# Optimization experiments

Hardware: AMD Instinct MI355X
Metric: run time of the kernel (lower is better)

Reference implementation:

```python
import math
import jax
import jax.numpy as jnp
from jax import lax

D_MODEL = 1024
BATCH = 2
SEQ = 16384
DEPTH = 2

GRID_W = 64
CTX_LEN = 256
N_MOD = 9
D_FF = 2816
RMS_EPS = 1e-6
LN_EPS = 1e-5
F32 = jnp.float32
NEG_INF = -1e30

GLA_HEADS = 4
GLA_DK = 32
GLA_DV = 64
GLA_RANK = 16
GLA_GATE_TAU = 16.0
GLA_CHUNK = 64

NA_HEADS = 4
NA_DIM = 64
NA_ROWS = 8
NA_COLS = 16

DIFF_HEADS = 4
DIFF_DK = 32
DIFF_DV = 64
Q_BLOCK = 128
ROPE_BASE = 10000.0

CONV_CH = 256
CONV_K = 31

D_MIX = GLA_HEADS * GLA_DV + NA_HEADS * NA_DIM + DIFF_HEADS * DIFF_DV + CONV_CH
PROJ_SIZES = (GLA_HEADS * GLA_DK, GLA_HEADS * GLA_DK, GLA_HEADS * GLA_DV, GLA_HEADS * GLA_DV, GLA_RANK, GLA_RANK,
              NA_HEADS * NA_DIM, NA_HEADS * NA_DIM, NA_HEADS * NA_DIM,
              DIFF_HEADS * 2 * DIFF_DK, DIFF_HEADS * 2 * DIFF_DK, DIFF_HEADS * DIFF_DV,
              2 * CONV_CH)
D_PROJ = sum(PROJ_SIZES)


def rms_norm(x, w):
    xf = x.astype(F32)
    y = xf * lax.rsqrt(jnp.mean(xf * xf, axis=-1, keepdims=True) + RMS_EPS)
    return (y * w.astype(F32)).astype(x.dtype)


def layer_norm(x, g, b):
    xf = x.astype(F32)
    mu = jnp.mean(xf, axis=-1, keepdims=True)
    xc = xf - mu
    var = jnp.mean(xc * xc, axis=-1, keepdims=True)
    return (xc * lax.rsqrt(var + LN_EPS) * g.astype(F32) + b.astype(F32)).astype(x.dtype)


def modulate(x, shift, scale):
    return x * (1.0 + scale) + shift


def swiglu(h, w13, w2):
    a, u = jnp.split(h @ w13, 2, axis=-1)
    return (jax.nn.silu(a) * u) @ w2


def split_projection(z):
    offsets, acc = [], 0
    for s in PROJ_SIZES[:-1]:
        acc += s
        offsets.append(acc)
    return jnp.split(z, offsets, axis=-1)


def axial_rope_tables(seq, dim):
    t = jnp.arange(seq)
    row = (t // GRID_W).astype(F32)
    col = (t % GRID_W).astype(F32)
    half = dim // 2
    inv = 1.0 / (ROPE_BASE ** (jnp.arange(0, half, 2, dtype=F32) / half))
    ang_r = row[:, None] * inv
    ang_c = col[:, None] * inv
    ang = jnp.concatenate([ang_r, ang_r, ang_c, ang_c], axis=-1)
    return jnp.cos(ang), jnp.sin(ang)


def apply_rope(x, cos, sin):
    half = x.shape[-1] // 2

    def rot(u):
        u1, u2 = jnp.split(u, 2, axis=-1)
        return jnp.concatenate([-u2, u1], axis=-1)

    rotated = jnp.concatenate([rot(x[..., :half]), rot(x[..., half:])], axis=-1)
    cos = cos[None, :, None, :].astype(x.dtype)
    sin = sin[None, :, None, :].astype(x.dtype)
    return x * cos + rotated * sin


def softmax_attention(q, k, v):
    s = jnp.einsum('bqhd,bkhd->bhqk', q, k).astype(F32) * (q.shape[-1] ** -0.5)
    p = jax.nn.softmax(s, axis=-1).astype(v.dtype)
    return jnp.einsum('bhqk,bkhd->bqhd', p, v)


def gla_chunked(q, k, v, lg, s0):
    b_, l_, h_, dk = q.shape
    dv = v.shape[-1]
    n = l_ // GLA_CHUNK
    q, k, lg = [t.reshape(b_, n, GLA_CHUNK, h_, dk) for t in (q, k, lg)]
    v = v.reshape(b_, n, GLA_CHUNK, h_, dv)
    bcum = jnp.cumsum(lg, axis=2)
    blast = bcum[:, :, -1]
    q_in = q * jnp.exp(bcum)
    k_in = k * jnp.exp(-bcum)
    causal = jnp.tril(jnp.ones((GLA_CHUNK, GLA_CHUNK), dtype=bool))
    a = jnp.where(causal, jnp.einsum('bnihd,bnjhd->bnhij', q_in, k_in), 0.0)
    o_intra = jnp.einsum('bnhij,bnjhv->bnihv', a, v)
    k_out = k * jnp.exp(blast[:, :, None] - bcum)
    u = jnp.einsum('bnjhd,bnjhv->bnhdv', k_out, v)
    decay = jnp.exp(blast)

    def step(s, inp):
        dc, uc = inp
        return dc[..., None] * s + uc, s

    s_fin, s_prev = lax.scan(step, s0, (jnp.moveaxis(decay, 1, 0), jnp.moveaxis(u, 1, 0)))
    s_prev = jnp.moveaxis(s_prev, 0, 1)
    o_inter = jnp.einsum('bnihd,bnhdv->bnihv', q_in, s_prev)
    return (o_intra + o_inter).reshape(b_, l_, h_, dv), s_fin


def gla_final_state(k, v, lg):
    bcum = jnp.cumsum(lg, axis=1)
    kk = k * jnp.exp(bcum[:, -1:] - bcum)
    return jnp.einsum('blhd,blhv->bhdv', kk, v)


def gla_output(o, g, norm_w):
    b_, l_ = o.shape[:2]
    return rms_norm(o, norm_w).reshape(b_, l_, GLA_HEADS * GLA_DV) * jax.nn.silu(g)


def gla_group(px, pc, wa_f, ba_f, wa_b, ba_b, norm_w, ctx_out):
    def prep(p):
        q, k, v, g, a_f, a_b = p
        b_, l_ = q.shape[:2]
        q = q.reshape(b_, l_, GLA_HEADS, GLA_DK) * (GLA_DK ** -0.5)
        k = k.reshape(b_, l_, GLA_HEADS, GLA_DK)
        v = v.reshape(b_, l_, GLA_HEADS, GLA_DV)
        lg_f = (jax.nn.log_sigmoid(a_f @ wa_f + ba_f) / GLA_GATE_TAU).reshape(b_, l_, GLA_HEADS, GLA_DK)
        lg_b = (jax.nn.log_sigmoid(a_b @ wa_b + ba_b) / GLA_GATE_TAU).reshape(b_, l_, GLA_HEADS, GLA_DK)
        return q, k, v, g, lg_f, lg_b

    def flip(t):
        return jnp.flip(t, axis=1)

    qx, kx, vx, gx, fx, bx = prep(px)
    qc, kc, vc, gc, fc, bc = prep(pc)
    if ctx_out:
        zero = jnp.zeros((qc.shape[0], GLA_HEADS, GLA_DK, GLA_DV), qc.dtype)
        oc_f, sc_f = gla_chunked(qc, kc, vc, fc, zero)
        oc_b, sc_b = gla_chunked(flip(qc), flip(kc), flip(vc), flip(bc), zero)
        oc = gla_output(oc_f + flip(oc_b), gc, norm_w)
    else:
        sc_f = gla_final_state(kc, vc, fc)
        sc_b = gla_final_state(flip(kc), flip(vc), flip(bc))
        oc = None
    ox_f, _ = gla_chunked(qx, kx, vx, fx, sc_f)
    ox_b, _ = gla_chunked(flip(qx), flip(kx), flip(vx), flip(bx), sc_b)
    return gla_output(ox_f + flip(ox_b), gx, norm_w), oc


def neighborhood_attention(q, k, v, kc, vc, rpb, rows):
    b_, l_, h_, d = q.shape
    wr = min(NA_ROWS, rows)
    r = jnp.arange(rows)
    row_start = jnp.clip(r - wr // 2, 0, rows - wr)
    row_idx = row_start[:, None] + jnp.arange(wr)
    qg = q.reshape(b_, rows, GRID_W, h_, d) * (d ** -0.5)
    kg = k.reshape(b_, rows, GRID_W, h_, d)[:, row_idx]
    vg = v.reshape(b_, rows, GRID_W, h_, d)[:, row_idx]
    col = jnp.arange(GRID_W)
    col_start = jnp.clip(col - NA_COLS // 2, 0, GRID_W - NA_COLS)
    in_win = (col[None, :] >= col_start[:, None]) & (col[None, :] < col_start[:, None] + NA_COLS)
    row_off = row_idx - r[:, None] + (NA_ROWS - 1)
    col_off = jnp.clip(col[None, :] - col[:, None] + (NA_COLS - 1), 0, 2 * NA_COLS - 2)
    bias = rpb[:, row_off][..., col_off]
    bias = jnp.transpose(bias, (1, 0, 3, 2, 4)).astype(F32)
    s_win = jnp.einsum('brqhd,brikhd->brhqik', qg, kg).astype(F32) + bias
    s_win = jnp.where(in_win[:, None, :], s_win, NEG_INF)
    s_ctx = jnp.einsum('brqhd,bchd->brhqc', qg, kc).astype(F32)
    nwin = wr * GRID_W
    s = jnp.concatenate([s_win.reshape(b_, rows, h_, GRID_W, nwin), s_ctx], axis=-1)
    p = jax.nn.softmax(s, axis=-1).astype(v.dtype)
    p_win = p[..., :nwin].reshape(b_, rows, h_, GRID_W, wr, GRID_W)
    out = (jnp.einsum('brhqik,brikhd->brqhd', p_win, vg)
           + jnp.einsum('brhqc,bchd->brqhd', p[..., nwin:], vc))
    return out.reshape(b_, l_, h_ * d)


def na_group(px, pc, rpb, rows, ctx_out):
    def heads(p):
        b_, l_ = p[0].shape[:2]
        return [t.reshape(b_, l_, NA_HEADS, NA_DIM) for t in p]

    q, k, v = heads(px)
    qc, kc, vc = heads(pc)
    ox = neighborhood_attention(q, k, v, kc, vc, rpb, rows)
    if not ctx_out:
        return ox, None
    oc = softmax_attention(qc, kc, vc)
    return ox, oc.reshape(oc.shape[0], oc.shape[1], NA_HEADS * NA_DIM)


def diff_softmax_pair(q1, q2, k1, k2, v, lam):
    scale = DIFF_DK ** -0.5
    s1 = jnp.einsum('bqhd,bkhd->bhqk', q1, k1).astype(F32) * scale
    s2 = jnp.einsum('bqhd,bkhd->bhqk', q2, k2).astype(F32) * scale
    p = jax.nn.softmax(s1, axis=-1) - lam * jax.nn.softmax(s2, axis=-1)
    return jnp.einsum('bhqk,bkhd->bqhd', p.astype(v.dtype), v)


def diff_output(o, norm_w, lambda_init):
    b_, l_ = o.shape[:2]
    return (rms_norm(o, norm_w) * (1.0 - lambda_init)).reshape(b_, l_, DIFF_HEADS * DIFF_DV)


def diff_group(px, pc, lq1, lk1, lq2, lk2, norm_w, lambda_init, cos, sin, ctx_out):
    def heads(p):
        q, k, v = p
        b_, l_ = q.shape[:2]
        q = q.reshape(b_, l_, DIFF_HEADS, 2, DIFF_DK)
        k = k.reshape(b_, l_, DIFF_HEADS, 2, DIFF_DK)
        return q[..., 0, :], q[..., 1, :], k[..., 0, :], k[..., 1, :], v.reshape(b_, l_, DIFF_HEADS, DIFF_DV)

    q1, q2, k1, k2, v = heads(px)
    q1, q2, k1, k2 = [apply_rope(t, cos, sin) for t in (q1, q2, k1, k2)]
    q1c, q2c, k1c, k2c, vc = heads(pc)
    lam = (jnp.exp(jnp.sum(lq1.astype(F32) * lk1.astype(F32)))
           - jnp.exp(jnp.sum(lq2.astype(F32) * lk2.astype(F32))) + lambda_init)
    k1a = jnp.concatenate([k1c, k1], axis=1)
    k2a = jnp.concatenate([k2c, k2], axis=1)
    va = jnp.concatenate([vc, v], axis=1)
    b_, l_ = q1.shape[:2]
    nb = l_ // Q_BLOCK

    def blocks(t):
        return jnp.swapaxes(t.reshape(b_, nb, Q_BLOCK, DIFF_HEADS, DIFF_DK), 0, 1)

    o = lax.map(lambda qs: diff_softmax_pair(qs[0], qs[1], k1a, k2a, va, lam), (blocks(q1), blocks(q2)))
    o = jnp.swapaxes(o, 0, 1).reshape(b_, l_, DIFF_HEADS, DIFF_DV)
    ox = diff_output(o, norm_w, lambda_init)
    if not ctx_out:
        return ox, None
    return ox, diff_output(diff_softmax_pair(q1c, q2c, k1c, k2c, vc, lam), norm_w, lambda_init)


def conformer_conv(z, dw, dw_b, ln_g, ln_b, pw, pw_b):
    a, gte = jnp.split(z, 2, axis=-1)
    u = a * jax.nn.sigmoid(gte)
    u = lax.conv_general_dilated(u, dw[:, None, :], window_strides=(1,),
                                 padding=[(CONV_K // 2, CONV_K // 2)],
                                 dimension_numbers=('NWC', 'WIO', 'NWC'),
                                 feature_group_count=CONV_CH) + dw_b
# ... rest of the reference not shown
```

## Files before the change

### kernel.hip

```cpp
#include <hip/hip_runtime.h>
#include <hip/hip_cooperative_groups.h>
#include <cstdio>
#include <cstdint>
namespace cg = cooperative_groups;
#define MK_PER_PHASE 0
namespace pg8 {
#define PG8_LAS __attribute__((address_space(3)))
typedef unsigned short bf16_t;
typedef short bf16x8 __attribute__((ext_vector_type(8)));
typedef float f32x4 __attribute__((ext_vector_type(4)));
typedef unsigned u32x4 __attribute__((ext_vector_type(4)));
constexpr int BM = 256, BK = 64, HALF = 128, HTB = HALF * BK * 2  , STAGE_BYTES = 8 * HTB, NXCD = 8, WGM = 8;

__host__ __device__ __forceinline__ int lds_byte(int r, int c) { const int st = (r >> 4) * 2 + (c >> 5), rr = r & 15, cc = c & 31, ob = rr * 64 + cc * 2; return st * 1024 + (ob ^ (((ob >> 9) & 1) << 5)); }
__host__ __device__ __forceinline__ void stage_rc(int b, int& R, int& C) { const int st = b / 1024, sb = b % 1024, swz = sb ^ (((sb >> 9) & 1) << 5); R = (st >> 1) * 16 + swz / 64; C = (st & 1) * 32 + (swz % 64) / 2; }
__host__ __device__ __forceinline__ int perm32(int rho) { const int n = rho >> 4, i = rho & 15; return 8 * (i >> 2) + 4 * n + (i & 3); }

struct Unit { int pm, pn; };
struct Gemm { const bf16_t* A; const bf16_t* Bt; int M, N, K; };

struct StaticOrder {
    int nM, nN, nwg, G, c;
    __host__ __device__ void init(int M, int N, int G_, int c_) { nM = M / BM; nN = N / BM; nwg = nM * nN; G = G_; c = c_; }
    __host__ __device__ bool next(int i, Unit& u) const {
// ... 156 lines not shown
__device__ __forceinline__ float bf2f(unsigned short h) { return __uint_as_float(((unsigned)h) << 16); }
__device__ __forceinline__ unsigned short f2bf(float f) { unsigned u = __float_as_uint(f); return (unsigned short)((u + 0x7fffu + ((u >> 16) & 1u)) >> 16); }
__device__ __forceinline__ unsigned pk2(float lo, float hi) { return (unsigned)f2bf(lo) | ((unsigned)f2bf(hi) << 16); }
__device__ __forceinline__ float wave_sum(float v) {
#pragma unroll
    for (int o = 1; o < 64; o <<= 1) v += __shfl_xor(v, o);
    return v;
}
__device__ __forceinline__ float silu_f(float x) { return x * __builtin_amdgcn_rcpf(1.0f + __expf(-x)); }
#define WAVE_SYNC() do { asm volatile("s_waitcnt lgkmcnt(0)" ::: "memory"); __builtin_amdgcn_wave_barrier(); } while (0)
__device__ __forceinline__ int row_of(int b, int c, int tk) { return (c < 4) ? (MX + b * CTXL + c * 64 + tk) : (b * SEQ + (c - 4) * 64 + tk); }
__device__ __forceinline__ float* hrow(const Args& a, int row) { return (row < MX) ? (a.out + (size_t)row * D) : ((float*)(a.ws + WS_HC) + (size_t)(row - MX) * D); }
__device__ __forceinline__ const float* modp(const Args& a, int layer, int g, int j) { return (const float*)(a.ws + WS_MOD) + ((size_t)(layer * 3 + g) * 9 + j) * D; }

struct EpiSwiglu {
    static constexpr bool PERM = true, AFTER_DRAIN = false;
    u16* O;
    __device__ __forceinline__ void operator()(const f32x4 (&acc)[2][2][4][2], const pg8::Unit& u, int wr, int wc, int fr, int fq) const {
        const int row0 = u.pm * 256 + wr * 64 + fr, col0 = u.pn * 128 + wc * 32 + 8 * fq;
#pragma unroll
        for (int ai = 0; ai < 2; ++ai)
#pragma unroll
            for (int m = 0; m < 4; ++m) {
                u16* rowp = O + (size_t)(row0 + ai * 128 + m * 16) * DFF + col0;
                const f32x4 a0 = acc[ai][0][m][0], a1 = acc[ai][0][m][1], u0 = acc[ai][1][m][0], u1 = acc[ai][1][m][1];
                float h[8];
#pragma unroll
                for (int e = 0; e < 4; ++e) { h[e] = silu_f(a0[e]) * u0[e]; h[4 + e] = silu_f(a1[e]) * u1[e]; }
                u32x4 w; w.x = pg8::cvt_pk_bf16(h[0], h[1]); w.y = pg8::cvt_pk_bf16(h[2], h[3]); w.z = pg8::cvt_pk_bf16(h[4], h[5]); w.w = pg8::cvt_pk_bf16(h[6], h[7]);
                *(u32x4*)rowp = w;
            }
    }
};
struct EpiResid {
    static constexpr bool PERM = false, AFTER_DRAIN = false;
    float* hx; float* hc; const float* gate0;
    float coef;
    __device__ __forceinline__ void operator()(const f32x4 (&acc)[2][2][4][2], const pg8::Unit& u, int wr, int wc, int fr, int fq) const {
        const int g = u.pm < 64 ? 0 : (u.pm < 128 ? 1 : 2);
        float* base = (u.pm < 128) ? (hx + (size_t)u.pm * 256 * D) : (hc + (size_t)(u.pm - 128) * 256 * D);
        const int row0 = wr * 64 + fr, col0 = u.pn * 256 + wc * 32 + 4 * fq;
        const float* gate = gate0 + (size_t)g * 9 * D;
        f32x4 gv[2][2];
#pragma unroll
        for (int bj = 0; bj < 2; ++bj)
#pragma unroll
            for (int n = 0; n < 2; ++n) gv[bj][n] = *(const f32x4*)(gate + col0 + bj * 128 + n * 16) * coef;
#pragma unroll
        for (int ai = 0; ai < 2; ++ai)
#pragma unroll
            for (int m = 0; m < 4; ++m) {
                float* rowp = base + (size_t)(row0 + ai * 128 + m * 16) * D + col0;
#pragma unroll
                for (int bj = 0; bj < 2; ++bj)
#pragma unroll
                    for (int n = 0; n < 2; ++n) { f32x4* p = (f32x4*)(rowp + bj * 128 + n * 16); *p = *p + gv[bj][n] * acc[ai][bj][m][n]; }
            }
    }
};
struct EpiProj {
    static constexpr bool PERM = true, AFTER_DRAIN = false;
    u16* O;
    __device__ __forceinline__ void operator()(const f32x4 (&acc)[2][2][4][2], const pg8::Unit& u, int wr, int wc, int fr, int fq) const {
        const int row0 = u.pm * 256 + wr * 64 + fr, col0 = u.pn * 256 + wc * 32 + 8 * fq;
#pragma unroll
        for (int ai = 0; ai < 2; ++ai)
#pragma unroll
            for (int m = 0; m < 4; ++m) {
                u16* rowp = O + (size_t)(row0 + ai * 128 + m * 16) * DPROJ;
#pragma unroll
                for (int bj = 0; bj < 2; ++bj) {
                    const int col = col0 + bj * 128;
                    if (col < DPROJ) {
                        const f32x4 v0 = acc[ai][bj][m][0], v1 = acc[ai][bj][m][1];
                        u32x4 w; w.x = pg8::cvt_pk_bf16(v0[0], v0[1]); w.y = pg8::cvt_pk_bf16(v0[2], v0[3]); w.z = pg8::cvt_pk_bf16(v1[0], v1[1]); w.w = pg8::cvt_pk_bf16(v1[2], v1[3]);
                        *(u32x4*)(rowp + col) = w;
                    }
                }
            }
    }
};

__device__ __forceinline__ void transpose_item(const float* W, int N, u16* WT, int K, int k0, int n0, int drow0, float* scr, int lane) {
#pragma unroll 8
    for (int i = 0; i < 32; ++i) { const int kk = 2 * i + (lane >> 5); scr[kk * 33 + (lane & 31)] = W[(size_t)(k0 + kk) * N + n0 + (lane & 31)]; }
    WAVE_SYNC();
    const int c = lane & 7;
#pragma unroll
    for (int j = 0; j < 4; ++j) {
        const int n = (lane >> 3) + 8 * j; const float* s = scr + (8 * c) * 33 + n;
        u32x4 o; o.x = pk2(s[0 * 33], s[1 * 33]); o.y = pk2(s[2 * 33], s[3 * 33]); o.z = pk2(s[4 * 33], s[5 * 33]); o.w = pk2(s[6 * 33], s[7 * 33]);
        *(u32x4*)(WT + (size_t)(drow0 + n) * K + k0 + 8 * c) = o;
    }
    WAVE_SYNC();
}

__device__ __forceinline__ void phase_prep(const Args& a, uchar* lds) {
    int tid = threadIdx.x; asm volatile("" : "+v"(tid)); const int lane = tid & 63, wave = tid >> 6, G = gridDim.x, bid = blockIdx.x;
    {
        float* sc = (float*)lds;
        float* red = sc + 3 * D;
        float* mod = (float*)(a.ws + WS_MOD);
        for (int i = tid; i < 3 * D; i += 512) { const int g = i >> 10, k = i & 1023; const float v = (g < 2) ? a.in[I_C][g * D + k] : a.in[I_CCTX][k]; sc[i] = silu_f(v); }
        __syncthreads();
        for (int u = bid; u < 2 * 144; u += G) {
            const int l = u / 144, cgp = u % 144, kc = tid >> 6, col = tid & 63;
            const float* w = a.in[I_ADAW] + ((size_t)l * D + kc * 128) * 9216 + cgp * 64 + col;
            float a0 = 0.f, a1 = 0.f, a2 = 0.f;
#pragma unroll 8
            for (int kk = 0; kk < 128; ++kk) { const float wv = w[(size_t)kk * 9216]; const int k = kc * 128 + kk; a0 += sc[k] * wv; a1 += sc[D + k] * wv; a2 += sc[2 * D + k] * wv; }
            red[(kc * 3 + 0) * 64 + col] = a0; red[(kc * 3 + 1) * 64 + col] = a1; red[(kc * 3 + 2) * 64 + col] = a2;
            __syncthreads();
            if (tid < 192) {
                const int g = tid >> 6, cc = tid & 63; float s = a.in[I_ADAB][l * 9216 + cgp * 64 + cc];
#pragma unroll
                for (int k8 = 0; k8 < 8; ++k8) s += red[(k8 * 3 + g) * 64 + cc];
                mod[(size_t)(l * 3 + g) * 9216 + cgp * 64 + cc] = s;
            }
            __syncthreads();
        }
        __syncthreads();
    }
    if (bid == 0) {
        float* tr = (float*)(a.ws + WS_MISC);
        for (int i = tid; i < 2560; i += 512) {
            const int j = i & 7; const int pos = (i < 2048) ? (i >> 3) : ((i - 2048) >> 3);
            const double inv = ((j & 1) ? 0.31622776601683794 : 1.0) * ((j >> 1) == 0 ? 1.0 : ((j >> 1) == 1 ? 0.1 : ((j >> 1) == 2 ? 0.01 : 0.001))), ang = (double)pos * inv;
            float* dst = (i < 2048) ? (tr + (size_t)i * 2) : (tr + 4096 + (size_t)(i - 2048) * 2);
            dst[0] = (float)cos(ang); dst[1] = (float)sin(ang);
        }
    }
    if (bid == (1 % G) && wave < 2) {
        const float* rpb = a.in[I_RPB] + wave * 4 * 15 * 31; float m = 0.f;
        for (int i = lane; i < 4 * 15 * 31; i += 64) m = fmaxf(m, fabsf(rpb[i]));
#pragma unroll
        for (int o = 1; o < 64; o <<= 1) m = fmaxf(m, __shfl_xor(m, o));
        if (lane == 0) ((float*)(a.ws + WS_MISC))[8192 + wave] = m;
    }
    {
        const size_t gt = (size_t)bid * 512 + tid, GT = (size_t)G * 512;
        for (int l = 0; l < 2; ++l) { u32x4* z = (u32x4*)((u16*)(a.ws + WS_WIN) + ((size_t)l * NPROJ + DPROJ) * D);
            for (size_t i = gt; i < (size_t)(NPROJ - DPROJ) * D / 8; i += GT) z[i] = (u32x4){0u, 0u, 0u, 0u}; }
    }
    {
        float* scr = (float*)lds + wave * (64 * 33);
        const int gw = bid * 8 + wave, NGW = G * 8;
        constexpr int I13 = 16 * 176, I2 = 44 * 32, IIN = 16 * 89, IOUT = 16 * 32, IPW = 4 * 8;
        constexpr int NIT = 4 * I13 + 4 * I2 + 2 * IIN + 2 * IOUT + 2 * IPW;
        for (int it = gw; it < NIT; it += NGW) {
            int r = it;
            if (r < 4 * I13) { const int mi = r / I13; r -= mi * I13; const int l = mi >> 1, f = mi & 1, kb = r / 176, nb = r % 176, n0 = nb * 32;
                const int j = (n0 < DFF) ? n0 : n0 - DFF; const int drow0 = 256 * (j >> 7) + (j & 127) + ((n0 < DFF) ? 0 : 128);
                transpose_item(a.in[f ? I_F2W13 : I_F1W13] + (size_t)l * D * 2 * DFF, 2 * DFF, (u16*)(a.ws + WS_W13) + (size_t)mi * 2 * DFF * D, D, kb * 64, n0, drow0, scr, lane); continue; }
            r -= 4 * I13;
            if (r < 4 * I2) { const int mi = r / I2; r -= mi * I2; const int l = mi >> 1, f = mi & 1, kb = r / 32, nb = r % 32;
                transpose_item(a.in[f ? I_F2W2 : I_F1W2] + (size_t)l * DFF * D, D, (u16*)(a.ws + WS_W2) + (size_t)mi * D * DFF, DFF, kb * 64, nb * 32, nb * 32, scr, lane); continue; }
            r -= 4 * I2;
            if (r < 2 * IIN) { const int l = r / IIN; r -= l * IIN; const int kb = r / 89, nb = r % 89;
                transpose_item(a.in[I_WIN] + (size_t)l * D * DPROJ, DPROJ, (u16*)(a.ws + WS_WIN) + (size_t)l * NPROJ * D, D, kb * 64, nb * 32, nb * 32, scr, lane); continue; }
            r -= 2 * IIN;
            if (r < 2 * IOUT) { const int l = r / IOUT; r -= l * IOUT; const int kb = r / 32, nb = r % 32;
                transpose_item(a.in[I_WOUT] + (size_t)l * D * D, D, (u16*)(a.ws + WS_WOUT) + (size_t)l * D * D, D, kb * 64, nb * 32, nb * 32, scr, lane); continue; }
            r -= 2 * IOUT;
            { const int l = r / IPW; r -= l * IPW; const int kb = r / 8, nb = r % 8;
                transpose_item(a.in[I_CPW] + (size_t)l * 256 * 256, 256, (u16*)(a.ws + WS_PWT) + (size_t)l * 256 * 256, 256, kb * 64, nb * 32, nb * 32, scr, lane); }
        }
    }
}

__device__ __forceinline__ void phase_norm(const Args& a, int layer, int which, int M, bool first) {
    int tid = threadIdx.x; asm volatile("" : "+v"(tid)); const int lane = tid & 63, wave = tid >> 6;
    const float* nw = a.in[which == 0 ? I_NF1 : (which == 1 ? I_NMIX : I_NF2)] + (size_t)layer * D;
    u16* A = (u16*)(a.ws + WS_A);
    for (int row = blockIdx.x * 8 + wave; row < M; row += gridDim.x * 8) {
        const float* src = first ? ((row < MX) ? a.in[I_X] + (size_t)row * D : a.in[I_CTX] + (size_t)(row - MX) * D) : hrow(a, row);
        const int g = row < SEQ ? 0 : (row < MX ? 1 : 2);
        const float* sh = modp(a, layer, g, 3 * which), * scl = modp(a, layer, g, 3 * which + 1);
        f32x4 v[4]; float ss = 0.f;
#pragma unroll
        for (int j = 0; j < 4; ++j) { v[j] = ((const f32x4*)src)[lane + 64 * j]; ss += (v[j].x * v[j].x + v[j].y * v[j].y) + (v[j].z * v[j].z + v[j].w * v[j].w); }
        if (first) { f32x4* hd = (f32x4*)hrow(a, row);
#pragma unroll
            for (int j = 0; j < 4; ++j) hd[lane + 64 * j] = v[j]; }
        const float rstd = rsqrtf(wave_sum(ss) * (1.0f / D) + 1e-6f);
        u32x2* o = (u32x2*)(A + (size_t)row * D);
#pragma unroll
        for (int j = 0; j < 4; ++j) {
            const f32x4 w4 = ((const f32x4*)nw)[lane + 64 * j], s4 = ((const f32x4*)scl)[lane + 64 * j], b4 = ((const f32x4*)sh)[lane + 64 * j];
            const f32x4 y = (v[j] * rstd) * w4 * (s4 + 1.0f) + b4;
            u32x2 p; p.x = pk2(y.x, y.y); p.y = pk2(y.z, y.w); o[lane + 64 * j] = p;
        }
    }
// ... 118 lines not shown
        for (int d = 0; d < 32; ++d) {
            if (dir == 0) { const float t = __shfl_up(bc[d], off); if (lane >= off) bc[d] += t; }
            else { const float t = __shfl_down(bc[d], off); if (lane + off < 64) bc[d] += t; }
        }
    }
}
__device__ __forceinline__ int gla_scan_idx(int dir, int c) { return dir == 0 ? c : ((c < 4) ? 3 - c : 263 - c); }

__device__ __forceinline__ void gla_g1_wave(const Args& a, int layer, int b, int c, int h, int dir, uchar* wlds, int lane) {
    asm volatile("" : "+v"(lane));
    const int fr = lane & 15, fq = lane >> 4;
    const u16* P = (const u16*)(a.ws + WS_X);
    const u16* prow = P + (size_t)row_of(b, c, lane) * DPROJ;
    u16* VT = (u16*)wlds;
    u16* KT = (u16*)(wlds + 8192);
    float* U = (float*)(a.ws + WS_U); float* DEC = (float*)(a.ws + WS_DEC);
    {
        bf16x8 vr[8];
#pragma unroll
        for (int q = 0; q < 8; ++q) vr[q] = ((const bf16x8*)(prow + C_GV + h * 64))[q];
#pragma unroll
        for (int q = 0; q < 8; ++q)
#pragma unroll
            for (int i = 0; i < 8; ++i) VT[(q * 8 + i) * 64 + lane] = (u16)vr[q][i];
    }
    float bc[32];
    gla_bcum(a, layer, prow, h, dir, lane, bc);
    const int n = gla_scan_idx(dir, c);
    const size_t sidx = ((size_t)((b * 2 + dir) * 4 + h) * NCH + n);
    {
        f32x4* bcp = (f32x4*)((float*)(a.ws + WS_BC) + ((((size_t)((b * 2 + dir) * 4 + h) * NCH + c) * 64 + lane) * 32));
#pragma unroll
        for (int q = 0; q < 8; ++q) bcp[q] = (f32x4){bc[q * 4], bc[q * 4 + 1], bc[q * 4 + 2], bc[q * 4 + 3]};
    }
    {
        bf16x8 kr[4];
#pragma unroll
        for (int q = 0; q < 4; ++q) kr[q] = ((const bf16x8*)(prow + C_GK + h * 32))[q];
#pragma unroll
        for (int d = 0; d < 32; ++d) { const float bl = __shfl(bc[d], dir ? 0 : 63); KT[d * 64 + lane] = f2bf(bf2f((u16)kr[d >> 3][d & 7]) * __expf(bl - bc[d])); }
    }
    if (lane == (dir ? 0 : 63)) {
#pragma unroll
        for (int q = 0; q < 8; ++q) { f32x4 o;
#pragma unroll
            for (int e = 0; e < 4; ++e) o[e] = __expf(bc[q * 4 + e]);
            ((f32x4*)(DEC + sidx * 32))[q] = o; }
    }
    WAVE_SYNC();
    f32x4 acc[4][2];
#pragma unroll
    for (int dvb = 0; dvb < 4; ++dvb)
#pragma unroll
        for (int db = 0; db < 2; ++db) acc[dvb][db] = (f32x4){0.f, 0.f, 0.f, 0.f};
#pragma unroll
    for (int ks = 0; ks < 2; ++ks) {
        bf16x8 kf[2];
#pragma unroll
        for (int db = 0; db < 2; ++db) kf[db] = *(const bf16x8*)(KT + (db * 16 + fr) * 64 + ks * 32 + fq * 8);
#pragma unroll
        for (int dvb = 0; dvb < 4; ++dvb) {
            const bf16x8 vf = *(const bf16x8*)(VT + (dvb * 16 + fr) * 64 + ks * 32 + fq * 8);
#pragma unroll
            for (int db = 0; db < 2; ++db) acc[dvb][db] = __builtin_amdgcn_mfma_f32_16x16x32_bf16(vf, kf[db], acc[dvb][db], 0, 0, 0);
        }
    }
    float* ub = U + sidx * 2048;
#pragma unroll
    for (int dvb = 0; dvb < 4; ++dvb)
#pragma unroll
        for (int db = 0; db < 2; ++db) *(f32x4*)(ub + (db * 16 + fr) * 64 + dvb * 16 + fq * 4) = acc[dvb][db];
    WAVE_SYNC();
}
__device__ __forceinline__ void gla_scan(const Args& a, uchar* lds) {
    int tid = threadIdx.x; asm volatile("" : "+v"(tid));
    float* U = (float*)(a.ws + WS_U); const float* DEC = (const float*)(a.ws + WS_DEC);
    float* PL = (float*)lds;
    const int seg = tid >> 7, el = tid & 127;
    constexpr int SEGN = NCH / 4;
    for (int blk = blockIdx.x; blk < 16 * 16; blk += gridDim.x) {
        const int seq = blk >> 4, e = (blk & 15) * 128 + el, d = e >> 6;
        float* u = U + ((size_t)seq * NCH + seg * SEGN) * 2048 + e; const float* dc = DEC + ((size_t)seq * NCH + seg * SEGN) * 32 + d;
        float pr = 1.f, s = 0.f;
#pragma unroll 5
        for (int n = 0; n < SEGN; ++n) { const float un = u[(size_t)n * 2048], dn = dc[n * 32]; s = dn * s + un; pr *= dn; }
        __syncthreads();
        PL[(seg * 128 + el) * 2] = pr; PL[(seg * 128 + el) * 2 + 1] = s;
        __syncthreads();
        float s0 = 0.f;
        for (int k = 0; k < seg; ++k) s0 = PL[(k * 128 + el) * 2] * s0 + PL[(k * 128 + el) * 2 + 1];
        s = s0;
#pragma unroll 5
        for (int n = 0; n < SEGN; ++n) { const float un = u[(size_t)n * 2048], dn = dc[n * 32]; u[(size_t)n * 2048] = s; s = dn * s + un; }
    }
    __syncthreads();
}
__device__ __forceinline__ void gla_g3_wave(const Args& a, int layer, int wu, uchar* wlds, int lane) {
    asm volatile("" : "+v"(lane));
    const int h = __builtin_amdgcn_readfirstlane(wu & 3), bc_ = __builtin_amdgcn_readfirstlane(wu >> 2), b = bc_ / NCH, c = bc_ % NCH;
    const int fr = lane & 15, fq = lane >> 4;
    const u16* P = (const u16*)(a.ws + WS_X);
    const int row_l = row_of(b, c, lane);
    const u16* prow = P + (size_t)row_l * DPROJ;
    u16* R0 = (u16*)wlds;
    u16* ST = (u16*)(wlds + 4096);
    u16* VT = (u16*)(wlds + 8192);
    const float* U = (const float*)(a.ws + WS_U);
    {
        bf16x8 vr[8];
#pragma unroll
        for (int q = 0; q < 8; ++q) vr[q] = ((const bf16x8*)(prow + C_GV + h * 64))[q];
#pragma unroll
        for (int q = 0; q < 8; ++q)
#pragma unroll
            for (int i = 0; i < 8; ++i) VT[(q * 8 + i) * 64 + lane] = (u16)vr[q][i];
    }
    f32x4 O[4][4];
#pragma unroll
    for (int qb = 0; qb < 4; ++qb)
#pragma unroll
        for (int dvb = 0; dvb < 4; ++dvb) O[qb][dvb] = (f32x4){0.f, 0.f, 0.f, 0.f};
#pragma unroll 1
    for (int dir = 0; dir < 2; ++dir) {
        const int n = gla_scan_idx(dir, c);
        const float* sp = U + ((size_t)((b * 2 + dir) * 4 + h) * NCH + n) * 2048;
        u32x4 qpk[4], kpk[4];
        {
            const f32x4* bcp = (const f32x4*)((const float*)(a.ws + WS_BC) + ((((size_t)((b * 2 + dir) * 4 + h) * NCH + c) * 64 + lane) * 32));
#pragma unroll
            for (int q = 0; q < 4; ++q) {
                const bf16x8 qr = ((const bf16x8*)(prow + C_GQ + h * 32))[q], kr = ((const bf16x8*)(prow + C_GK + h * 32))[q];
                const f32x4 b0 = bcp[2 * q], b1 = bcp[2 * q + 1];
                float e[8];
#pragma unroll
                for (int i = 0; i < 4; ++i) { e[i] = __expf(b0[i]); e[4 + i] = __expf(b1[i]); }
                unsigned wq[4], wk[4];
#pragma unroll
                for (int i = 0; i < 4; ++i) {
                    wq[i] = pk2(bf2f((u16)qr[2 * i]) * 0.17677669529663687f * e[2 * i], bf2f((u16)qr[2 * i + 1]) * 0.17677669529663687f * e[2 * i + 1]);
                    wk[i] = pk2(bf2f((u16)kr[2 * i]) * __builtin_amdgcn_rcpf(e[2 * i]), bf2f((u16)kr[2 * i + 1]) * __builtin_amdgcn_rcpf(e[2 * i + 1]));
                }
                qpk[q] = (u32x4){wq[0], wq[1], wq[2], wq[3]}; kpk[q] = (u32x4){wk[0], wk[1], wk[2], wk[3]};
            }
        }
        WAVE_SYNC();
#pragma unroll
        for (int q = 0; q < 4; ++q) ((u32x4*)(R0 + lane * 32))[q] = qpk[q];
#pragma unroll
        for (int q = 0; q < 4; ++q) { u32x4 o; unsigned w[4];
#pragma unroll
            for (int i = 0; i < 4; ++i) { const int d = q * 8 + 2 * i; w[i] = pk2(sp[d * 64 + lane], sp[(d + 1) * 64 + lane]); }
            o.x = w[0]; o.y = w[1]; o.z = w[2]; o.w = w[3]; ((u32x4*)(ST + lane * 32))[q] = o; }
        WAVE_SYNC();
        bf16x8 qf[4];
#pragma unroll
        for (int qb = 0; qb < 4; ++qb) qf[qb] = *(const bf16x8*)(R0 + (qb * 16 + fr) * 32 + fq * 8);
        WAVE_SYNC();
#pragma unroll
        for (int q = 0; q < 4; ++q) ((u32x4*)(R0 + lane * 32))[q] = kpk[q];
        WAVE_SYNC();
#pragma unroll
        for (int dvb = 0; dvb < 4; ++dvb) {
            const bf16x8 sf = *(const bf16x8*)(ST + (dvb * 16 + fr) * 32 + fq * 8);
#pragma unroll
            for (int qb = 0; qb < 4; ++qb) O[qb][dvb] = __builtin_amdgcn_mfma_f32_16x16x32_bf16(sf, qf[qb], O[qb][dvb], 0, 0, 0);
        }
#pragma unroll
        for (int ip = 0; ip < 2; ++ip) {
            const bf16x8 kf0 = *(const bf16x8*)(R0 + ((2 * ip) * 16 + fr) * 32 + fq * 8), kf1 = *(const bf16x8*)(R0 + ((2 * ip + 1) * 16 + fr) * 32 + fq * 8);
            bf16x8 pf[4];
#pragma unroll
            for (int qb = 0; qb < 4; ++qb) {
                f32x4 a0 = (f32x4){0.f, 0.f, 0.f, 0.f}, a1 = a0;
                a0 = __builtin_amdgcn_mfma_f32_16x16x32_bf16(kf0, qf[qb], a0, 0, 0, 0);
                a1 = __builtin_amdgcn_mfma_f32_16x16x32_bf16(kf1, qf[qb], a1, 0, 0, 0);
// ... 434 lines not shown
                mlo |= bit << idx; }
    }
    f32x4 O[2][4];
#pragma unroll
    for (int qq = 0; qq < 2; ++qq)
#pragma unroll
        for (int dvb = 0; dvb < 4; ++dvb) O[qq][dvb] = (f32x4){0.f, 0.f, 0.f, 0.f};
    const int lo = min(max(8 * g - 4, 0), 248), hi = min(max(8 * g + 3, 0), 248) + 7, nwin = hi - lo + 1, ntiles = nwin + 4;
    const int sr = tid >> 3, pc = tid & 7;
    auto kaddr = [&](int t) -> const u16* { const int krow = (t < nwin) ? (b * SEQ + (lo + t) * 64 + sr) : (MX + b * CTXL + (t - nwin) * 64 + sr); return P + (size_t)krow * DPROJ + C_NK + h * 64 + pc * 8; };
    auto vaddr = [&](int t) -> const u16* { const int key0 = (t < nwin) ? (CTXL + (lo + t) * 64) : ((t - nwin) * 64); return VTN + (size_t)sr * NKEY + key0 + pc * 8; };
    bf16x8 kreg = *(const bf16x8*)kaddr(0), vreg = *(const bf16x8*)vaddr(0);
    __syncthreads();
#pragma unroll 1
    for (int t = 0; t < ntiles; ++t) {
        u16* Kb = Ks + (t & 1) * 64 * 64; u16* Vb = Vs + (t & 1) * 64 * 72;
        *(bf16x8*)(Kb + sr * 64 + ((pc ^ ((sr >> 1) & 7)) * 8)) = kreg; *(bf16x8*)(Vb + sr * 72 + pc * 8) = vreg;
        __syncthreads();
        if (t + 1 < ntiles) { kreg = *(const bf16x8*)kaddr(t + 1); vreg = *(const bf16x8*)vaddr(t + 1); }
        const bool win = t < nwin; const int kr = lo + t;
        if (win && (kr < rsw || kr > rsw + 7)) continue;
        float bl[3][4];
        if (win) {
#pragma unroll
            for (int dl = 0; dl < 3; ++dl)
#pragma unroll
                for (int j = 0; j < 4; ++j) { const int co = min(max(16 * (dl - 1) + fq * 4 + j - fr + 15, 0), 30); bl[dl][j] = rpb[(kr - r + 7) * 31 + co] * LOG2E; }
        }
#pragma unroll
        for (int i = 0; i < 2; ++i) {
            bf16x8 kf[2][2], vf[4];
#pragma unroll
            for (int kbb = 0; kbb < 2; ++kbb)
#pragma unroll
                for (int ks = 0; ks < 2; ++ks) kf[kbb][ks] = *(const bf16x8*)(Kb + ((2 * i + kbb) * 16 + fr) * 64 + (((ks * 4 + fq) ^ (fr >> 1)) * 8));
#pragma unroll
            for (int dvb = 0; dvb < 4; ++dvb) { const u16* vp = Vb + (dvb * 16 + fr) * 72 + (2 * i) * 16 + fq * 4;
                const s16x4 vlo = *(const s16x4*)vp, vhi = *(const s16x4*)(vp + 16); vf[dvb] = __builtin_shufflevector(vlo, vhi, 0, 1, 2, 3, 4, 5, 6, 7); }
#pragma unroll
            for (int qq = 0; qq < 2; ++qq) {
                const int qblk = 2 * QH + qq;
                if (win && ((qblk == 0 && i == 1) || (qblk == 3 && i == 0))) continue;
                f32x4 p[2];
#pragma unroll
                for (int kbb = 0; kbb < 2; ++kbb) {
                    const int kb = 2 * i + kbb, dl = kb - qblk;
                    if (win && (dl < -1 || dl > 1)) { p[kbb] = (f32x4){0.f, 0.f, 0.f, 0.f}; continue; }
                    f32x4 acc;
#pragma unroll
                    for (int j = 0; j < 4; ++j) {
                        float iv = negb[qq];
                        if (win) { const int idx = (qq * 4 + kb) * 4 + j; const bool inw = (mlo >> idx) & 1u;
                            iv = inw ? (bl[(dl + 1) < 0 ? 0 : ((dl + 1) > 2 ? 2 : (dl + 1))][j] + negb[qq]) : -1e30f; }
                        acc[j] = iv;
                    }
#pragma unroll
                    for (int ks = 0; ks < 2; ++ks) acc = __builtin_amdgcn_mfma_f32_16x16x32_bf16(kf[kbb][ks], qf[qq][ks], acc, 0, 0, 0);
#pragma unroll
                    for (int j = 0; j < 4; ++j) acc[j] = __builtin_amdgcn_exp2f(acc[j]);
                    ls[qq] += (acc[0] + acc[1]) + (acc[2] + acc[3]);
                    p[kbb] = acc;
                }
                const bf16x8 pf = pack8(p[0], p[1]);
#pragma unroll
                for (int dvb = 0; dvb < 4; ++dvb) O[qq][dvb] = __builtin_amdgcn_mfma_f32_16x16x32_bf16(vf[dvb], pf, O[qq][dvb], 0, 0, 0);
            }
        }
    }
    u16* MIX = (u16*)(a.ws + WS_A);
#pragma unroll
    for (int qq = 0; qq < 2; ++qq) {
        const int qblk = 2 * QH + qq;
        float l = ls[qq]; l += __shfl_xor(l, 16); l += __shfl_xor(l, 32);
        const float il = 1.0f / l; const int qrow = b * SEQ + r * 64 + qblk * 16 + fr;
#pragma unroll
        for (int dvb = 0; dvb < 4; ++dvb) {
            u32x2 w; w.x = pk2(O[qq][dvb][0] * il, O[qq][dvb][1] * il); w.y = pk2(O[qq][dvb][2] * il, O[qq][dvb][3] * il);
            *(u32x2*)(MIX + (size_t)qrow * D + 256 + h * 64 + dvb * 16 + fq * 4) = w;
        }
    }
}


#ifndef PROBE_DIFF
#define PROBE_DIFF 1
#endif
#ifndef PROBE_NA
#define PROBE_NA 1
#endif
#ifndef PROBE_G13
#define PROBE_G13 1
#endif
#ifndef PROBE_G1
#define PROBE_G1 1
#endif
#ifndef PROBE_PREP
#define PROBE_PREP 1
#endif
#ifndef PROBE_SYNC
#define PROBE_SYNC 0
#endif
#ifndef PROBE_CONV
#define PROBE_CONV 1
#endif
#ifndef PROBE_G3
#define PROBE_G3 1
#endif
#ifndef PROBE_NORM
#define PROBE_NORM 1
#endif
template <int PHMASK, int PH> __device__ __forceinline__ void phase_body(const Args& a, unsigned char* lds) {
    int tid = threadIdx.x; asm volatile("" : "+v"(tid)); const int lane = tid & 63, wave = __builtin_amdgcn_readfirstlane(tid >> 6), G = gridDim.x, bid = blockIdx.x;
    u16* const Abuf = (u16*)(a.ws + WS_A);
    u16* const Xbuf = (u16*)(a.ws + WS_X);
    if constexpr (PH == 0) { if constexpr ((PHMASK & 1) != 0) for (int rep = 0; rep < PROBE_PREP; ++rep) phase_prep(a, lds); }
    else if constexpr (PH == NPHASE - 1) { if constexpr ((PHMASK & 2) != 0) phase_final(a); }
    else {
        constexpr int layer = (PH - 1) / 12, sp = (PH - 1) % 12;
        constexpr bool last = (layer == 1);
        constexpr int Mpost = last ? MX : MT;
        if constexpr (sp == 0) { if constexpr ((PHMASK & 2) != 0) for (int rep = 0; rep < PROBE_NORM; ++rep) phase_norm(a, layer, 0, MT, layer == 0); }
        if constexpr (sp == 3) { if constexpr ((PHMASK & 2) != 0) for (int rep = 0; rep < PROBE_NORM; ++rep) phase_norm(a, layer, 1, MT, false); }
        if constexpr (sp == 9) { if constexpr ((PHMASK & 2) != 0) for (int rep = 0; rep < PROBE_NORM; ++rep) phase_norm(a, layer, 2, Mpost, false); }
        if constexpr ((sp == 1 || sp == 10) && (PHMASK & 4)) {
            const int M = (sp == 1) ? MT : Mpost;
            pg8::Gemm g{Abuf, (const u16*)(a.ws + WS_W13) + (size_t)(layer * 2 + (sp == 1 ? 0 : 1)) * 2 * DFF * D, M, 2 * DFF, D};
            pg8::StaticOrder S; S.init(M, 2 * DFF, G, bid);
            EpiSwiglu E{Xbuf};
            for (int rep = 0; rep < PROBE_G13; ++rep) pg8::gemm_phase<EpiSwiglu, pg8::StaticOrder, true, true>((LAS unsigned char*)lds, g, S, E);
        }
        if constexpr ((sp == 2 || sp == 11) && (PHMASK & 4)) {
            const int M = (sp == 2) ? MT : Mpost;
            pg8::Gemm g{Xbuf, (const u16*)(a.ws + WS_W2) + (size_t)(layer * 2 + (sp == 2 ? 0 : 1)) * D * DFF, M, D, DFF};
            pg8::StaticOrder S; S.init(M, D, G, bid);
            EpiResid E{a.out, (float*)(a.ws + WS_HC), modp(a, layer, 0, sp == 2 ? 2 : 8), 0.5f};
            pg8::gemm_phase<EpiResid, pg8::StaticOrder, true, true>((LAS unsigned char*)lds, g, S, E);
        }
        if constexpr (sp == 4 && (PHMASK & 4)) {
            pg8::Gemm g{Abuf, (const u16*)(a.ws + WS_WIN) + (size_t)layer * NPROJ * D, MT, NPROJ, D};
            pg8::StaticOrder S; S.init(MT, NPROJ, G, bid);
            EpiProj E{Xbuf};
            pg8::gemm_phase<EpiProj, pg8::StaticOrder, true, true>((LAS unsigned char*)lds, g, S, E);
        }
        if constexpr (sp == 5) {
            if constexpr ((PHMASK & 8) != 0) for (int u = bid; u < 2 * NCH; u += G) prep_unit(a, layer, u, lds);
            __syncthreads();
            if constexpr ((PHMASK & 16) != 0) for (int rep = 0; rep < PROBE_G1; ++rep) {
                const int gw = bid * 8 + wave, NGW = G * 8;
                for (int wu = gw; wu < 4096; wu += NGW) {
                    const int dir = wu & 1, h = (wu >> 1) & 3, xc = (wu >> 3) & 255, b = wu >> 11;
                    gla_g1_wave(a, layer, b, xc + 4, h, dir, lds + wave * 16384, lane);
                }
                for (int j = 0; j < 64; ++j) if ((j * 32) % NGW == gw) {
                    const int dir = j & 1, h = (j >> 1) & 3, c = (j >> 3) & 3, b = j >> 5;
                    gla_g1_wave(a, layer, b, c, h, dir, lds + wave * 16384, lane);
                }
            }
            __syncthreads();
            const int ncu = last ? 1024 : 1040;
            if constexpr ((PHMASK & 32) != 0) {
                bf16x8 wf[2][8];
                { const u16* PWT = (const u16*)(a.ws + WS_PWT) + (size_t)layer * 256 * 256; const int fr = lane & 15, fq = lane >> 4;
#pragma unroll
                  for (int nbi = 0; nbi < 2; ++nbi)
#pragma unroll
                    for (int ks = 0; ks < 8; ++ks) wf[nbi][ks] = *(const bf16x8*)(PWT + (size_t)((wave * 2 + nbi) * 16 + fr) * 256 + ks * 32 + fq * 8); }
                for (int rep = 0; rep < PROBE_CONV; ++rep) for (int u = bid; u < ncu; u += G) conv_unit(a, layer, u, lds, wf);
            }
        }
        if constexpr (sp == 6) {
            if constexpr ((PHMASK & 64) != 0) gla_scan(a, lds);
            if constexpr ((PHMASK & 128) != 0) for (int rep = 0; rep < PROBE_NA; ++rep) for (int u = bid; u < 512; u += G) { const int uu = u >> 1; if (u & 1) na_unit<1>(a, layer, uu >> 7, (uu >> 5) & 3, uu & 31, lds); else na_unit<0>(a, layer, uu >> 7, (uu >> 5) & 3, uu & 31, lds); }
            if constexpr ((PHMASK & 128) != 0 && !last) for (int wu = bid * 8 + wave; wu < 2 * 4 * 16; wu += G * 8) na_wave(a, layer, true, wu, lane);
            if constexpr ((PHMASK & 256) != 0) for (int rep = 0; rep < PROBE_DIFF; ++rep) for (int u = bid; u < 512; u += G) { const int b = u >> 8, h = (u >> 6) & 3, qb = u & 63; diff_unit(a, layer, b, h, b * SEQ + qb * 256, NCH, lds); }
            if constexpr ((PHMASK & 256) != 0 && !last) for (int u = bid; u < 8; u += G) { const int b = u >> 2, h = u & 3; diff_unit(a, layer, b, h, MX + b * CTXL, 4, lds); }
        }
        if constexpr (sp == 7) {
            __syncthreads();
            if constexpr ((PHMASK & 512) != 0) for (int rep = 0; rep < PROBE_G3; ++rep) for (int wu = bid * 8 + wave; wu < 2 * NCH * 4; wu += G * 8) { const int c = (wu >> 2) % NCH; if (last && c < 4) continue; gla_g3_wave(a, layer, wu, lds + wave * 16384, lane); }
        }
        if constexpr (sp == 8 && (PHMASK & 4)) {
            pg8::Gemm g{Abuf, (const u16*)(a.ws + WS_WOUT) + (size_t)layer * D * D, Mpost, D, D};
            pg8::StaticOrder S; S.init(Mpost, D, G, bid);
            EpiResid E{a.out, (float*)(a.ws + WS_HC), modp(a, layer, 0, 5), 1.0f};
            pg8::gemm_phase<EpiResid, pg8::StaticOrder, true, true>((LAS unsigned char*)lds, g, S, E);
        }
    }
}
template <int PHMASK, int PH> __device__ __forceinline__ void run_phase(const Args& a, int lo, int hi, unsigned char* lds, cg::grid_group& grid, const XcdBarrier& bar) {
    if (lo <= PH && PH < hi) { if (PH > lo) { if (PH == lo + 1) grid.sync(); else xcd_barrier(bar); } phase_body<PHMASK, PH>(a, lds); }
}
template <int PHMASK> __device__ __forceinline__ void run_phases(const Args& a, unsigned char* lds) {
    cg::grid_group grid = cg::this_grid();
    const int lo = a.ph_lo, hi = a.ph_hi;
    volatile LAS unsigned* st = (volatile LAS unsigned*)((LAS unsigned char*)lds + 131072);
    if (threadIdx.x < 2) st[threadIdx.x] = 0u;
    __syncthreads();
    const XcdBarrier bar = xcd_barrier_post((unsigned*)(a.ws + WS_CTL) + 16384, st);
#define RP(k) run_phase<PHMASK, k>(a, lo, hi, lds, grid, bar);
    RP(0) RP(1) RP(2) RP(3) RP(4) RP(5) RP(6) RP(7) RP(8) RP(9) RP(10) RP(11) RP(12) RP(13) RP(14) RP(15) RP(16) RP(17) RP(18) RP(19) RP(20) RP(21) RP(22) RP(23) RP(24) RP(25)
#undef RP
}
extern __shared__ __attribute__((aligned(16))) unsigned char dyn_lds[];
template <int PM> __global__ void __launch_bounds__(512, 2) part_fwd(Args a) { run_phases<PM>(a, dyn_lds); }
#ifndef MK_PER_PHASE
#define MK_PER_PHASE 0
#endif
#if !MK_PER_PHASE
__global__ void __launch_bounds__(512, 2) mega_fwd(Args a) { run_phases<0xFFFF>(a, dyn_lds); }
#define MAIN_KERNEL mega_fwd
#else
#define MAIN_KERNEL part_fwd<4>
#endif
#ifndef MK_PER_PHASE
#define MK_PER_PHASE 0
#endif
extern "C" void kernel_launch(void* const* d_in, const int* in_sizes, int n_in, void* d_out, int out_size, void* d_ws, size_t ws_size, hipStream_t stream) {
    static int grid = 0;
    if (grid == 0) {
        if (n_in != 33 || ws_size < WS_END) { fprintf(stderr, "kernel_launch: unexpected n_in %d / ws_size %zu (need %zu)\n", n_in, ws_size, (size_t)WS_END); grid = -1; return; }
        int dev = 0, cus = 0, per_cu = 0;
        hipGetDevice(&dev); hipDeviceGetAttribute(&cus, hipDeviceAttributeMultiprocessorCount, dev);
        if (hipFuncSetAttribute((const void*)MAIN_KERNEL, hipFuncAttributeMaxDynamicSharedMemorySize, LDS_BYTES) != hipSuccess) { fprintf(stderr, "kernel_launch: hipFuncSetAttribute failed\n"); grid = -1; return; }
#if MK_PER_PHASE
        (void)hipFuncSetAttribute((const void*)part_fwd<1>, hipFuncAttributeMaxDynamicSharedMemorySize, LDS_BYTES); (void)hipFuncSetAttribute((const void*)part_fwd<2>, hipFuncAttributeMaxDynamicSharedMemorySize, LDS_BYTES);
        (void)hipFuncSetAttribute((const void*)part_fwd<4>, hipFuncAttributeMaxDynamicSharedMemorySize, LDS_BYTES); (void)hipFuncSetAttribute((const void*)part_fwd<56>, hipFuncAttributeMaxDynamicSharedMemorySize, LDS_BYTES);
        (void)hipFuncSetAttribute((const void*)part_fwd<448>, hipFuncAttributeMaxDynamicSharedMemorySize, LDS_BYTES); (void)hipFuncSetAttribute((const void*)part_fwd<512>, hipFuncAttributeMaxDynamicSharedMemorySize, LDS_BYTES);
#endif
        if (hipOccupancyMaxActiveBlocksPerMultiprocessor(&per_cu, (const void*)MAIN_KERNEL, 512, LDS_BYTES) != hipSuccess || per_cu < 1) { fprintf(stderr, "kernel_launch: occupancy query says %d\n", per_cu); per_cu = 1; }
        (void)hipGetLastError();
        grid = cus;
    }
    if (grid < 0) return;
    (void)hipMemsetAsync((char*)d_ws + WS_CTL, 0, 131072, stream);
    Args a{};
    for (int i = 0; i < 33; ++i) a.in[i] = (const float*)d_in[i];
    a.out = (float*)d_out; a.ws = (unsigned char*)d_ws;
#if MK_PER_PHASE
    for (int ph = 0; ph < NPHASE; ++ph) {
        a.ph_lo = ph; a.ph_hi = ph + 1;
        const int sp = (ph == 0 || ph == NPHASE - 1) ? -1 : (ph - 1) % 12;
        if (ph == 0) hipLaunchKernelGGL(part_fwd<1>, dim3(grid), dim3(512), LDS_BYTES, stream, a);
        else if (sp == -1 || sp == 0 || sp == 3 || sp == 9) hipLaunchKernelGGL(part_fwd<2>, dim3(grid), dim3(512), LDS_BYTES, stream, a);
        else if (sp == 5) hipLaunchKernelGGL(part_fwd<56>, dim3(grid), dim3(512), LDS_BYTES, stream, a);
        else if (sp == 6) hipLaunchKernelGGL(part_fwd<448>, dim3(grid), dim3(512), LDS_BYTES, stream, a);
        else if (sp == 7) hipLaunchKernelGGL(part_fwd<512>, dim3(grid), dim3(512), LDS_BYTES, stream, a);
        else hipLaunchKernelGGL(part_fwd<4>, dim3(grid), dim3(512), LDS_BYTES, stream, a);
    }
#else
    a.ph_lo = 0; a.ph_hi = NPHASE;
    void* args[] = {&a};
    hipError_t e = hipLaunchCooperativeKernel((const void*)mega_fwd, dim3(grid), dim3(512), args, LDS_BYTES, stream);
    if (e != hipSuccess) fprintf(stderr, "kernel_launch: cooperative launch failed: %s (grid %d)\n", hipGetErrorString(e), grid);
#endif
}
```

Measured before the change: 6.024 ms.

## Split context rows out of residual GEMMs into a split-K small GEMM

The FFN down-projection and token-mixing output GEMMs now run the big tiled GEMM only over the latent rows, not latent plus context. A new split-K MFMA routine handles the 512 context rows, reducing partial sums across waves in LDS and applying the gated residual with the context modulation. This avoids padding the tile grid for the small context tail and lets that tail use all blocks. It also raises unroll factors in the adaLN, transpose and GLA scan loops and batches the transpose loads into registers. The extra pass costs one more sweep through the weights and more register pressure.

```diff
diff --git a/kernel.hip b/kernel.hip
--- a/kernel.hip
+++ b/kernel.hip
@@ -262,8 +262,11 @@
 };
 
 __device__ __forceinline__ void transpose_item(const float* W, int N, u16* WT, int K, int k0, int n0, int drow0, float* scr, int lane) {
-#pragma unroll 8
-    for (int i = 0; i < 32; ++i) { const int kk = 2 * i + (lane >> 5); scr[kk * 33 + (lane & 31)] = W[(size_t)(k0 + kk) * N + n0 + (lane & 31)]; }
+    float wv[32];
+#pragma unroll
+    for (int i = 0; i < 32; ++i) { const int kk = 2 * i + (lane >> 5); wv[i] = W[(size_t)(k0 + kk) * N + n0 + (lane & 31)]; }
+#pragma unroll
+    for (int i = 0; i < 32; ++i) { const int kk = 2 * i + (lane >> 5); scr[kk * 33 + (lane & 31)] = wv[i]; }
     WAVE_SYNC();
     const int c = lane & 7;
 #pragma unroll
@@ -287,7 +290,7 @@
             const int l = u / 144, cgp = u % 144, kc = tid >> 6, col = tid & 63;
             const float* w = a.in[I_ADAW] + ((size_t)l * D + kc * 128) * 9216 + cgp * 64 + col;
             float a0 = 0.f, a1 = 0.f, a2 = 0.f;
-#pragma unroll 8
+#pragma unroll 32
             for (int kk = 0; kk < 128; ++kk) { const float wv = w[(size_t)kk * 9216]; const int k = kc * 128 + kk; a0 += sc[k] * wv; a1 += sc[D + k] * wv; a2 += sc[2 * D + k] * wv; }
             red[(kc * 3 + 0) * 64 + col] = a0; red[(kc * 3 + 1) * 64 + col] = a1; red[(kc * 3 + 2) * 64 + col] = a2;
             __syncthreads();
@@ -572,7 +575,7 @@
         const int seq = blk >> 4, e = (blk & 15) * 128 + el, d = e >> 6;
         float* u = U + ((size_t)seq * NCH + seg * SEGN) * 2048 + e; const float* dc = DEC + ((size_t)seq * NCH + seg * SEGN) * 32 + d;
         float pr = 1.f, s = 0.f;
-#pragma unroll 5
+#pragma unroll 13
         for (int n = 0; n < SEGN; ++n) { const float un = u[(size_t)n * 2048], dn = dc[n * 32]; s = dn * s + un; pr *= dn; }
         __syncthreads();
         PL[(seg * 128 + el) * 2] = pr; PL[(seg * 128 + el) * 2 + 1] = s;
@@ -580,7 +583,7 @@
         float s0 = 0.f;
         for (int k = 0; k < seg; ++k) s0 = PL[(k * 128 + el) * 2] * s0 + PL[(k * 128 + el) * 2 + 1];
         s = s0;
-#pragma unroll 5
+#pragma unroll 13
         for (int n = 0; n < SEGN; ++n) { const float un = u[(size_t)n * 2048], dn = dc[n * 32]; u[(size_t)n * 2048] = s; s = dn * s + un; }
     }
     __syncthreads();
@@ -1181,6 +1184,50 @@
 }
 
 
+__device__ __forceinline__ void ctx_resid_gemm(const Args& a, const u16* A, const u16* Bt, int K, const float* gate, float coef, uchar* lds) {
+    int tid = threadIdx.x; asm volatile("" : "+v"(tid)); const int lane = tid & 63, wave = __builtin_amdgcn_readfirstlane(tid >> 6), fr = lane & 15, fq = lane >> 4;
+    float* red = (float*)lds;
+    float* Hc = (float*)(a.ws + WS_HC);
+    const int nks = K >> 5;
+    for (int tile = blockIdx.x; tile < 256; tile += gridDim.x) {
+        const int row0 = (tile >> 4) * 32, col0 = (tile & 15) * 64;
+        f32x4 acc[2][4];
+#pragma unroll
+        for (int rb = 0; rb < 2; ++rb)
+#pragma unroll
+            for (int cb = 0; cb < 4; ++cb) acc[rb][cb] = (f32x4){0.f, 0.f, 0.f, 0.f};
+#pragma unroll 4
+        for (int ks = wave; ks < nks; ks += 8) {
+            bf16x8 af[2], bfr[4];
+#pragma unroll
+            for (int rb = 0; rb < 2; ++rb) af[rb] = *(const bf16x8*)(A + (size_t)(row0 + rb * 16 + fr) * K + ks * 32 + fq * 8);
+#pragma unroll
+            for (int cb = 0; cb < 4; ++cb) bfr[cb] = *(const bf16x8*)(Bt + (size_t)(col0 + cb * 16 + fr) * K + ks * 32 + fq * 8);
+#pragma unroll
+            for (int rb = 0; rb < 2; ++rb)
+#pragma unroll
+                for (int cb = 0; cb < 4; ++cb) acc[rb][cb] = __builtin_amdgcn_mfma_f32_16x16x32_bf16(bfr[cb], af[rb], acc[rb][cb], 0, 0, 0);
+        }
+        __syncthreads();
+#pragma unroll
+        for (int rb = 0; rb < 2; ++rb)
+#pragma unroll
+            for (int cb = 0; cb < 4; ++cb) *(f32x4*)(red + wave * 2048 + (rb * 16 + fr) * 64 + cb * 16 + fq * 4) = acc[rb][cb];
+        __syncthreads();
+        {
+            const int idx = tid * 4, rr = idx >> 6, cc = idx & 63;
+            f32x4 sum = (f32x4){0.f, 0.f, 0.f, 0.f};
+#pragma unroll
+            for (int w = 0; w < 8; ++w) sum = sum + *(const f32x4*)(red + w * 2048 + idx);
+            const f32x4 gv = *(const f32x4*)(gate + col0 + cc) * coef;
+            f32x4* p = (f32x4*)(Hc + (size_t)(row0 + rr) * D + col0 + cc);
+            *p = *p + gv * sum;
+        }
+    }
+    __syncthreads();
+}
+
+
 #ifndef PROBE_DIFF
 #define PROBE_DIFF 1
 #endif
@@ -1212,7 +1259,7 @@
     int tid = threadIdx.x; asm volatile("" : "+v"(tid)); const int lane = tid & 63, wave = __builtin_amdgcn_readfirstlane(tid >> 6), G = gridDim.x, bid = blockIdx.x;
     u16* const Abuf = (u16*)(a.ws + WS_A);
     u16* const Xbuf = (u16*)(a.ws + WS_X);
-    if constexpr (PH == 0) { if constexpr ((PHMASK & 1) != 0) for (int rep = 0; rep < PROBE_PREP; ++rep) phase_prep(a, lds); }
+    if constexpr (PH == 0) { if constexpr ((PHMASK & 1) != 0) for (int rep = 0; rep < PROBE_PREP; ++rep) { __syncthreads(); phase_prep(a, lds); } }
     else if constexpr (PH == NPHASE - 1) { if constexpr ((PHMASK & 2) != 0) phase_final(a); }
     else {
         constexpr int layer = (PH - 1) / 12, sp = (PH - 1) % 12;
@@ -1229,11 +1276,13 @@
             for (int rep = 0; rep < PROBE_G13; ++rep) pg8::gemm_phase<EpiSwiglu, pg8::StaticOrder, true, true>((LAS unsigned char*)lds, g, S, E);
         }
         if constexpr ((sp == 2 || sp == 11) && (PHMASK & 4)) {
-            const int M = (sp == 2) ? MT : Mpost;
-            pg8::Gemm g{Xbuf, (const u16*)(a.ws + WS_W2) + (size_t)(layer * 2 + (sp == 2 ? 0 : 1)) * D * DFF, M, D, DFF};
-            pg8::StaticOrder S; S.init(M, D, G, bid);
+            constexpr bool with_ctx = (sp == 2) || !last;
+            const u16* W2t = (const u16*)(a.ws + WS_W2) + (size_t)(layer * 2 + (sp == 2 ? 0 : 1)) * D * DFF;
+            pg8::Gemm g{Xbuf, W2t, MX, D, DFF};
+            pg8::StaticOrder S; S.init(MX, D, G, bid);
             EpiResid E{a.out, (float*)(a.ws + WS_HC), modp(a, layer, 0, sp == 2 ? 2 : 8), 0.5f};
             pg8::gemm_phase<EpiResid, pg8::StaticOrder, true, true>((LAS unsigned char*)lds, g, S, E);
+            if constexpr (with_ctx) ctx_resid_gemm(a, Xbuf + (size_t)MX * DFF, W2t, DFF, modp(a, layer, 2, sp == 2 ? 2 : 8), 0.5f, lds);
         }
         if constexpr (sp == 4 && (PHMASK & 4)) {
             pg8::Gemm g{Abuf, (const u16*)(a.ws + WS_WIN) + (size_t)layer * NPROJ * D, MT, NPROJ, D};
@@ -1279,10 +1328,12 @@
             if constexpr ((PHMASK & 512) != 0) for (int rep = 0; rep < PROBE_G3; ++rep) for (int wu = bid * 8 + wave; wu < 2 * NCH * 4; wu += G * 8) { const int c = (wu >> 2) % NCH; if (last && c < 4) continue; gla_g3_wave(a, layer, wu, lds + wave * 16384, lane); }
         }
         if constexpr (sp == 8 && (PHMASK & 4)) {
-            pg8::Gemm g{Abuf, (const u16*)(a.ws + WS_WOUT) + (size_t)layer * D * D, Mpost, D, D};
-            pg8::StaticOrder S; S.init(Mpost, D, G, bid);
+            const u16* Wot = (const u16*)(a.ws + WS_WOUT) + (size_t)layer * D * D;
+            pg8::Gemm g{Abuf, Wot, MX, D, D};
+            pg8::StaticOrder S; S.init(MX, D, G, bid);
             EpiResid E{a.out, (float*)(a.ws + WS_HC), modp(a, layer, 0, 5), 1.0f};
             pg8::gemm_phase<EpiResid, pg8::StaticOrder, true, true>((LAS unsigned char*)lds, g, S, E);
+            if constexpr (!last) ctx_resid_gemm(a, Abuf + (size_t)MX * D, Wot, D, modp(a, layer, 2, 5), 1.0f, lds);
         }
     }
 }
```

Measured after the change: 5.960 ms. About the same (-1.1%).
